# Optimization experiments

Measured on AMD Instinct MI355X. Metric: run time of the kernel, lower is better.

## Reference

```python
"""Hybrid decoder trunk: DEPTH macaron layers, each with parallel gated token mixers.

Per layer l:
  x = x + 0.5 * SwiGLU_1(RMSNorm(x))
  h = RMSNorm(x)
  p = h @ W_in   (one combined projection; columns partitioned among all mixers + branch gates)
  A = sliding-window GQA (window 128, rotary, per-head attention sinks), banded 128-query blocks
  B = multi-scale causal pooling (windows 2/4/8/16 per channel group, mean minus token), per-group linear, per-channel scale
  C = gated linear attention (low-rank data-dependent decay, chunked), per-head RMSNorm, swish output gate
  m = sum_b sigmoid(gate_b(h)) * (branch_b @ W_br_b)      (per-channel gates, one per branch)
  x = x + m @ W_out
  x = x + 0.5 * SwiGLU_2(RMSNorm(x))
out = RMSNorm(x)

Inputs: x (BATCH, SEQ, D_MODEL) float32, positions (BATCH, SEQ) int32, per-layer stacked weights.
Output: (BATCH, SEQ, D_MODEL).
"""
import jax, jax.numpy as jnp
from jax import lax

D_MODEL = 2048
BATCH = 4
SEQ = 2048
DEPTH = 4

ATT_HEADS = 12
ATT_KV_HEADS = 4
HEAD_DIM = 64
WINDOW = 128
ATT_BLOCK = 128
ROPE_THETA = 10000.0
ATT_Q_W = ATT_HEADS * HEAD_DIM
ATT_KV_W = ATT_KV_HEADS * HEAD_DIM
POOL_WINDOWS = (2, 4, 8, 16)
POOL_GROUPS = 4
POOL_GROUP_DIM = 192
POOL_WIDTH = POOL_GROUPS * POOL_GROUP_DIM
GLA_HEADS = 4
GLA_DK = 96
GLA_DV = 192
GLA_QK_W = GLA_HEADS * GLA_DK
GLA_V_W = GLA_HEADS * GLA_DV
GLA_LOWRANK = 16
GLA_TAU = 16.0
GLA_CHUNK = 64
N_BRANCH = 3
D_FF = 5632
EPS = 1e-6
W_IN_COLS = ATT_Q_W + 2 * ATT_KV_W + POOL_WIDTH + 2 * GLA_QK_W + 2 * GLA_V_W + GLA_LOWRANK + N_BRANCH * D_MODEL


def rms_norm(x, g):
    xf = x.astype(jnp.float32)
    y = xf * lax.rsqrt(jnp.mean(xf * xf, axis=-1, keepdims=True) + EPS)
    return (y * g.astype(jnp.float32)).astype(x.dtype)


def swiglu(h, wi, wo):
    a, b = jnp.split(h @ wi, 2, axis=-1)
    return (jax.nn.silu(a) * b) @ wo


def rope(x, positions):
    half = HEAD_DIM // 2
    inv_freq = ROPE_THETA ** (-jnp.arange(half, dtype=jnp.float32) / half)
    ang = positions.astype(jnp.float32)[..., None] * inv_freq
    cos = jnp.cos(ang)[:, :, None, :]
    sin = jnp.sin(ang)[:, :, None, :]
    xf = x.astype(jnp.float32)
    x1, x2 = xf[..., :half], xf[..., half:]
    out = jnp.concatenate([x1 * cos - x2 * sin, x2 * cos + x1 * sin], axis=-1)
    return out.astype(x.dtype)


def sliding_window_sink_attention(q, k, v, sinks):
    B, S, H, Dh = q.shape
    nb = S // ATT_BLOCK
    G = H // ATT_KV_HEADS
    qb = q.reshape(B, nb, ATT_BLOCK, ATT_KV_HEADS, G, Dh)
    kb = k.reshape(B, nb, ATT_BLOCK, ATT_KV_HEADS, Dh)
    vb = v.reshape(B, nb, ATT_BLOCK, ATT_KV_HEADS, Dh)
    pad = ((0, 0), (1, 0), (0, 0), (0, 0), (0, 0))
    kw = jnp.concatenate([jnp.pad(kb, pad)[:, :-1], kb], axis=2)
    vw = jnp.concatenate([jnp.pad(vb, pad)[:, :-1], vb], axis=2)
    s = jnp.einsum('bnqkgd,bnskd->bnkgqs', qb, kw, preferred_element_type=jnp.float32) * (HEAD_DIM ** -0.5)
    qi = jnp.arange(ATT_BLOCK)[:, None]
    si = jnp.arange(2 * ATT_BLOCK)[None, :]
    rel = ATT_BLOCK + qi - si
    band = (rel >= 0) & (rel < WINDOW)
    has_prev = (jnp.arange(nb) > 0)[:, None, None] | (si >= ATT_BLOCK)[None]
    mask = band[None] & has_prev
    s = jnp.where(mask[None, :, None, None], s, -jnp.inf)
    sink = sinks.astype(jnp.float32).reshape(ATT_KV_HEADS, G)[None, None, :, :, None, None]
    sink_col = jnp.broadcast_to(sink, s.shape[:-1] + (1,))
    p = jax.nn.softmax(jnp.concatenate([s, sink_col], axis=-1), axis=-1)[..., :-1]
    o = jnp.einsum('bnkgqs,bnskd->bnqkgd', p.astype(v.dtype), vw)
    return o.reshape(B, S, H * Dh)


def pool_mixer(u, w_pool, pool_scale):
    B, S, _ = u.shape
    uf = u.astype(jnp.float32)
    c = jnp.pad(jnp.cumsum(uf, axis=1), ((0, 0), (1, 0), (0, 0)))
    outs = []
    for gi, w in enumerate(POOL_WINDOWS):
        sl = slice(gi * POOL_GROUP_DIM, (gi + 1) * POOL_GROUP_DIM)
        cg = c[..., sl]
        upper = cg[:, 1:]
        lower = jnp.pad(cg, ((0, 0), (w - 1, 0), (0, 0)))[:, :S]
        cnt = jnp.minimum(jnp.arange(1, S + 1), w).astype(jnp.float32)[None, :, None]
        outs.append((upper - lower) / cnt - uf[..., sl])
    d = jnp.stack(outs, axis=2)
    y = jnp.einsum('bsgc,gcd->bsgd', d, w_pool.astype(jnp.float32)).reshape(B, S, POOL_WIDTH)
    return (y * pool_scale.astype(jnp.float32)).astype(u.dtype)


def gla_chunked(q, k, v, gk):
    B, S, H, dk = q.shape
    dv = v.shape[-1]
    nc = S // GLA_CHUNK

    def to_chunks(a):
        return a.reshape(B, nc, GLA_CHUNK, H, a.shape[-1]).transpose(1, 0, 3, 2, 4)

    q, k, v, gk = to_chunks(q * (GLA_DK ** -0.5)), to_chunks(k), to_chunks(v), to_chunks(gk)
    b = jnp.cumsum(gk, axis=3)
    b_last = b[..., -1:, :]
    q_t = q * jnp.exp(b)
    k_t = k * jnp.exp(-b)
    k_s = k * jnp.exp(b_last - b)
    causal = jnp.tril(jnp.ones((GLA_CHUNK, GLA_CHUNK), dtype=bool))
    a = jnp.where(causal, jnp.einsum('nbhid,nbhjd->nbhij', q_t, k_t), 0.0)
    o_intra = jnp.einsum('nbhij,nbhjv->nbhiv', a, v)

    def step(state, inp):
        qn, kn, vn, decay = inp
        o = jnp.einsum('bhid,bhdv->bhiv', qn, state)
        state = state * decay[:, :, 0, :, None] + jnp.einsum('bhjd,bhjv->bhdv', kn, vn)
        return state, o

    s0 = jnp.zeros((B, H, dk, dv), jnp.float32)
    _, o_inter = lax.scan(step, s0, (q_t, k_s, v, jnp.exp(b_last)))
    o = o_intra + o_inter
    return o.transpose(1, 0, 3, 2, 4).reshape(B, S, H, dv)


def hybrid_mixer(h, positions, w_in, b_gate, att_sinks, w_pool, pool_scale, w_gla_a2, b_gla_a,
                 gla_norm, w_br_att, w_br_pool, w_br_gla, w_out):
    B, S, _ = h.shape
    proj = h @ w_in
    sizes = [ATT_Q_W, ATT_KV_W, ATT_KV_W, POOL_WIDTH, GLA_QK_W, GLA_QK_W, GLA_V_W, GLA_V_W, GLA_LOWRANK]
    points, acc = [], 0
    for sz in sizes:
        acc += sz
        points.append(acc)
    qa, ka, va, pu, qg, kg, vg, og, lr, gate_logits = jnp.split(proj, points, axis=-1)

    qa = rope(qa.reshape(B, S, ATT_HEADS, HEAD_DIM), positions)
    ka = rope(ka.reshape(B, S, ATT_KV_HEADS, HEAD_DIM), positions)
    va = va.reshape(B, S, ATT_KV_HEADS, HEAD_DIM)
    y_att = sliding_window_sink_attention(qa, ka, va, att_sinks)

    y_pool = pool_mixer(pu, w_pool, pool_scale)

    f32 = jnp.float32
    gk = jax.nn.log_sigmoid((lr @ w_gla_a2).astype(f32) + b_gla_a.astype(f32)) / GLA_TAU
    o = gla_chunked(qg.astype(f32).reshape(B, S, GLA_HEADS, GLA_DK),
                    kg.astype(f32).reshape(B, S, GLA_HEADS, GLA_DK),
                    vg.astype(f32).reshape(B, S, GLA_HEADS, GLA_DV),
                    gk.reshape(B, S, GLA_HEADS, GLA_DK))
    o = o * lax.rsqrt(jnp.mean(o * o, axis=-1, keepdims=True) + EPS)
    o = o.reshape(B, S, GLA_V_W) * gla_norm.astype(f32) * jax.nn.silu(og.astype(f32))
    y_gla = o.astype(h.dtype)

    gates = jax.nn.sigmoid(gate_logits.astype(f32) + b_gate.astype(f32)).reshape(B, S, N_BRANCH, D_MODEL)
    merged = (gates[:, :, 0] * (y_att @ w_br_att).astype(f32)
              + gates[:, :, 1] * (y_pool @ w_br_pool).astype(f32)
              + gates[:, :, 2] * (y_gla @ w_br_gla).astype(f32))
    return merged.astype(h.dtype) @ w_out


def setup_inputs(seed: int = 0) -> dict:
    key = jax.random.key(seed)
    ks = jax.random.split(key, 24)
    L, D, F = DEPTH, D_MODEL, D_FF

    def nrm(k, shape, scale):
        return jax.random.normal(k, shape, jnp.float32) * scale

    def gain(k, shape):
        return 1.0 + 0.02 * jax.random.normal(k, shape, jnp.float32)

    offsets = jax.random.randint(ks[1], (BATCH, 1), 0, 4096, dtype=jnp.int32)
    positions = offsets + jnp.arange(SEQ, dtype=jnp.int32)[None, :]
    return {
        "x": jax.random.normal(ks[0], (BATCH, SEQ, D), jnp.float32),
        "positions": positions,
        "norm_ffn1": gain(ks[2], (L, D)),
        "ffn1_wi": nrm(ks[3], (L, D, 2 * F), D ** -0.5),
        "ffn1_wo": nrm(ks[4], (L, F, D), F ** -0.5),
        "norm_mix": gain(ks[5], (L, D)),
        "w_in": nrm(ks[6], (L, D, W_IN_COLS), D ** -0.5),
        "b_gate": nrm(ks[7], (L, N_BRANCH * D), 0.02),
        "att_sinks": nrm(ks[8], (L, ATT_HEADS), 0.5),
        "w_pool": nrm(ks[9], (L, POOL_GROUPS, POOL_GROUP_DIM, POOL_GROUP_DIM), POOL_GROUP_DIM ** -0.5),
        "pool_scale": gain(ks[10], (L, POOL_WIDTH)),
        "w_gla_a2": nrm(ks[11], (L, GLA_LOWRANK, GLA_QK_W), GLA_LOWRANK ** -0.5),
        "b_gla_a": nrm(ks[12], (L, GLA_QK_W), 0.1),
        "gla_norm": gain(ks[13], (L, GLA_V_W)),
        "w_br_att": nrm(ks[14], (L, ATT_Q_W, D), ATT_Q_W ** -0.5),
        "w_br_pool": nrm(ks[15], (L, POOL_WIDTH, D), POOL_WIDTH ** -0.5),
        "w_br_gla": nrm(ks[16], (L, GLA_V_W, D), GLA_V_W ** -0.5),
        "w_out": nrm(ks[17], (L, D, D), D ** -0.5),
        "norm_ffn2": gain(ks[18], (L, D)),
        "ffn2_wi": nrm(ks[19], (L, D, 2 * F), D ** -0.5),
        "ffn2_wo": nrm(ks[20], (L, F, D), F ** -0.5),
        "norm_final": gain(ks[21], (D,)),
    }


def reference(x, positions, norm_ffn1, ffn1_wi, ffn1_wo, norm_mix, w_in, b_gate, att_sinks, w_pool,
              pool_scale, w_gla_a2, b_gla_a, gla_norm, w_br_att, w_br_pool, w_br_gla, w_out,
              norm_ffn2, ffn2_wi, ffn2_wo, norm_final):
    for l in range(DEPTH):
        x = x + 0.5 * swiglu(rms_norm(x, norm_ffn1[l]), ffn1_wi[l], ffn1_wo[l])
        h = rms_norm(x, norm_mix[l])
        x = x + hybrid_mixer(h, positions, w_in[l], b_gate[l], att_sinks[l], w_pool[l], pool_scale[l],
                             w_gla_a2[l], b_gla_a[l], gla_norm[l], w_br_att[l], w_br_pool[l],
                             w_br_gla[l], w_out[l])
        x = x + 0.5 * swiglu(rms_norm(x, norm_ffn2[l]), ffn2_wi[l], ffn2_wo[l])
    return rms_norm(x, norm_final)
```

## Files before the change

### kernel.hip

```cpp
#include <hip/hip_runtime.h>
#include <cstdio>
#include <cstdint>
#include <cmath>
namespace pg8 {
#define PG8_LAS __attribute__((address_space(3)))
typedef unsigned short bf16_t;
typedef short bf16x8 __attribute__((ext_vector_type(8)));
typedef float f32x4 __attribute__((ext_vector_type(4)));
typedef unsigned u32x4 __attribute__((ext_vector_type(4)));
constexpr int BM = 256, BK = 64, HALF = 128, HTB = HALF * BK * 2  , STAGE_BYTES = 8 * HTB, NXCD = 8, WGM = 8;

__host__ __device__ __forceinline__ int lds_byte(int r, int c) { const int st = (r >> 4) * 2 + (c >> 5), rr = r & 15, cc = c & 31, ob = rr * 64 + cc * 2; return st * 1024 + (ob ^ (((ob >> 9) & 1) << 5)); }
__host__ __device__ __forceinline__ void stage_rc(int b, int& R, int& C) { const int st = b / 1024, sb = b % 1024, swz = sb ^ (((sb >> 9) & 1) << 5); R = (st >> 1) * 16 + swz / 64; C = (st & 1) * 32 + (swz % 64) / 2; }
__host__ __device__ __forceinline__ int perm32(int rho) { const int n = rho >> 4, i = rho & 15; return 8 * (i >> 2) + 4 * n + (i & 3); }

__host__ __device__ __forceinline__ size_t blk_off(int r, int c, int C) { return ((size_t)(r >> 6) * (size_t)(C >> 6) + (size_t)(c >> 6)) * 4096 + (size_t)(r & 63) * 64 + (size_t)(c & 63); }
struct Unit { int pm, pn, seg; };
struct Gemm { const bf16_t* A; const bf16_t* Bt; int M, N, K; size_t segA = 0, segB = 0; };

struct StaticOrder {
    int nM, nN, nwg, G, c;
    __host__ __device__ void init(int M, int N, int G_, int c_) { nM = M / BM; nN = N / BM; nwg = nM * nN; G = G_; c = c_; }
    __host__ __device__ bool next(int i, Unit& u) const {
        const long L = (long)i * G + c; if (L >= nwg) return false;
        int wgid = (int)L; { const int q = nwg / NXCD, r = nwg % NXCD, xcd = wgid % NXCD, off = wgid / NXCD; wgid = (xcd < r ? xcd * (q + 1) : r * (q + 1) + (xcd - r) * q) + off; }
        const int nig = WGM * nN, gid = wgid / nig, fm = gid * WGM, gsz = (nM - fm) < WGM ? (nM - fm) : WGM;
        u.pm = fm + ((wgid % nig) % gsz); u.pn = (wgid % nig) / gsz; u.seg = 0; return true;
    }
    __device__ __forceinline__ void a_ready(const Unit&) const {}
    __device__ __forceinline__ void done(const Unit&) const {}
};
// ... 19 lines not shown
#pragma unroll
        for (int ai = 0; ai < 2; ++ai)
#pragma unroll
            for (int m = 0; m < 4; ++m) { const int row = row0 + ai * HALF + m * 16; bf16_t* rowp = O + blk_off(row, hid0, ldo);
                const float rs = rsv[ai][m];
                f32x4 v0, v1;
#pragma unroll
                for (int j = 0; j < 4; ++j) { const float a0 = acc[ai][0][m][0][j] * rs, a1 = acc[ai][0][m][1][j] * rs;
                    v0[j] = a0 * sigmoid_f(a0) * (acc[ai][1][m][0][j] * rs); v1[j] = a1 * sigmoid_f(a1) * (acc[ai][1][m][1][j] * rs); }
                u32x4 w; w.x = cvt_pk_bf16(v0[0], v0[1]); w.y = cvt_pk_bf16(v0[2], v0[3]); w.z = cvt_pk_bf16(v1[0], v1[1]); w.w = cvt_pk_bf16(v1[2], v1[3]);
                *(u32x4*)rowp = w; }
    }
};
struct EpiResid {
    static constexpr bool PERM = true, AFTER_DRAIN = false, SEGMENTED = false;
    bf16_t* xb; unsigned long long* ssq_next; int ldc; float scale;
    __device__ __forceinline__ void operator()(const f32x4 (&acc)[2][2][4][2], const Unit& u, int wr, int wc, int fr, int fq) const {
        const int row0 = u.pm * BM + wr * 64 + fr, col0 = u.pn * BM + wc * 32 + 8 * fq;
#pragma unroll
        for (int ai = 0; ai < 2; ++ai) {
            u32x4 t[4][2];
#pragma unroll
            for (int m = 0; m < 4; ++m)
#pragma unroll
                for (int bj = 0; bj < 2; ++bj) t[m][bj] = *(const u32x4*)(xb + blk_off(row0 + ai * HALF + m * 16, col0 + bj * HALF, ldc));
#pragma unroll
            for (int m = 0; m < 4; ++m) { const int row = row0 + ai * HALF + m * 16; float ss = 0.f;
#pragma unroll
                for (int bj = 0; bj < 2; ++bj) { const u32x4 x = t[m][bj];
                    f32x4 v0 = (f32x4){bf_lo(x.x), bf_hi(x.x), bf_lo(x.y), bf_hi(x.y)} + acc[ai][bj][m][0] * scale, v1 = (f32x4){bf_lo(x.z), bf_hi(x.z), bf_lo(x.w), bf_hi(x.w)} + acc[ai][bj][m][1] * scale;
                    u32x4 w; w.x = cvt_pk_bf16(v0[0], v0[1]); w.y = cvt_pk_bf16(v0[2], v0[3]); w.z = cvt_pk_bf16(v1[0], v1[1]); w.w = cvt_pk_bf16(v1[2], v1[3]);
                    *(u32x4*)(xb + blk_off(row, col0 + bj * HALF, ldc)) = w;
                    ss += (v0[0] * v0[0] + v0[1] * v0[1]) + (v0[2] * v0[2] + v0[3] * v0[3]) + (v1[0] * v1[0] + v1[1] * v1[1]) + (v1[2] * v1[2] + v1[3] * v1[3]); }
                ss += __shfl_xor(ss, 16); ss += __shfl_xor(ss, 32);
                if (fq == 0) atomicAdd(ssq_next + row, (unsigned long long)(ss * 1048576.0f + 0.5f)); } }
    }
};
struct EpiProj {
    static constexpr bool PERM = true, AFTER_DRAIN = false, SEGMENTED = false;
    bf16_t* O; int ldo; const float* bias; int gate_tile0; const unsigned long long* ssq;
    __device__ __forceinline__ void operator()(const f32x4 (&acc)[2][2][4][2], const Unit& u, int wr, int wc, int fr, int fq) const {
        const int row0 = u.pm * BM + wr * 64 + fr, col0 = u.pn * BM + wc * 32 + 8 * fq;
        const bool gate = u.pn >= gate_tile0;
        PG8_LOAD_RSTD(rsv, ssq, row0)
        f32x4 bv[2][2];
#pragma unroll
        for (int bj = 0; bj < 2; ++bj)
#pragma unroll
            for (int n = 0; n < 2; ++n) bv[bj][n] = gate ? *(const f32x4*)(bias + (col0 - gate_tile0 * BM) + bj * HALF + 4 * n) : (f32x4){0.f, 0.f, 0.f, 0.f};
#pragma unroll
        for (int ai = 0; ai < 2; ++ai)
#pragma unroll
            for (int m = 0; m < 4; ++m) { const int row = row0 + ai * HALF + m * 16; bf16_t* rowp = O + (size_t)row * ldo + col0;
                const float rs = rsv[ai][m];
#pragma unroll
                for (int bj = 0; bj < 2; ++bj) { f32x4 v0 = acc[ai][bj][m][0] * rs + bv[bj][0], v1 = acc[ai][bj][m][1] * rs + bv[bj][1];
                    if (gate) {
#pragma unroll
                        for (int j = 0; j < 4; ++j) { v0[j] = sigmoid_f(v0[j]); v1[j] = sigmoid_f(v1[j]); } }
                    u32x4 w; w.x = cvt_pk_bf16(v0[0], v0[1]); w.y = cvt_pk_bf16(v0[2], v0[3]); w.z = cvt_pk_bf16(v1[0], v1[1]); w.w = cvt_pk_bf16(v1[2], v1[3]);
                    *(u32x4*)(rowp + bj * HALF) = w; } }
    }
};
struct EpiMergeSeg {
    static constexpr bool PERM = true, AFTER_DRAIN = false, SEGMENTED = true;
    const bf16_t* gate; int ldg; int gseg; bf16_t* outb; int ldc;
    __device__ __forceinline__ bool run(f32x4 (&acc)[2][2][4][2], const Unit& u, int wr, int wc, int fr, int fq) const {
        const int row0 = u.pm * BM + wr * 64 + fr, col0 = u.pn * BM + wc * 32 + 8 * fq;
        const bf16_t* gs = gate + (size_t)u.seg * gseg; const bool last = u.seg == 2;
// ... 10 lines not shown
#pragma unroll
                for (int bj = 0; bj < 2; ++bj) { const u32x4 a = ga[m][bj], b = gb[m][bj];
                    float f[8] = {bf_lo(a.x), bf_hi(a.x), bf_lo(a.y), bf_hi(a.y), bf_lo(a.z), bf_hi(a.z), bf_lo(a.w), bf_hi(a.w)};
                    if (!last) { const float d[8] = {bf_lo(b.x), bf_hi(b.x), bf_lo(b.y), bf_hi(b.y), bf_lo(b.z), bf_hi(b.z), bf_lo(b.w), bf_hi(b.w)};
#pragma unroll
                        for (int j = 0; j < 8; ++j) f[j] *= __builtin_amdgcn_rcpf(fmaxf(d[j], 1e-20f)); }
                    f32x4 v0 = acc[ai][bj][m][0], v1 = acc[ai][bj][m][1];
                    v0[0] *= f[0]; v0[1] *= f[1]; v0[2] *= f[2]; v0[3] *= f[3]; v1[0] *= f[4]; v1[1] *= f[5]; v1[2] *= f[6]; v1[3] *= f[7];
                    acc[ai][bj][m][0] = v0; acc[ai][bj][m][1] = v1;
                    if (last) { u32x4 w; w.x = cvt_pk_bf16(v0[0], v0[1]); w.y = cvt_pk_bf16(v0[2], v0[3]); w.z = cvt_pk_bf16(v1[0], v1[1]); w.w = cvt_pk_bf16(v1[2], v1[3]);
                        *(u32x4*)(outb + blk_off(row0 + ai * HALF + m * 16, col0 + bj * HALF, ldc)) = w; } } }
        return last;
    }
};

template <class Epi, class Sched, bool ALIGN_EPI = false, bool SP2 = false>
__device__ __forceinline__ void gemm_phase(PG8_LAS unsigned char* lds, const Gemm g, const Sched& S, const Epi& E) {
    int tid_o = threadIdx.x; asm volatile("" : "+v"(tid_o));
    const int tid = tid_o, wid = __builtin_amdgcn_readfirstlane(tid >> 6), lane = tid & 63, wr = wid >> 2, wc = wid & 3, fr = lane & 15, fq = lane >> 4;
    const int K = g.K, nt = K / BK;
    unsigned voffA[2], voffB[2];
#pragma unroll
    for (int i = 0; i < 2; ++i) { int R, C; stage_rc(tid * 16 + i * 8192, R, C); const int Rb = Epi::PERM ? ((R & ~31) + perm32(R & 31)) : R;
        voffA[i] = (unsigned)((R >> 6) * (K >> 6) * 4096 + (R & 63) * 64 + C) * 2u; voffB[i] = (unsigned)((Rb >> 6) * (K >> 6) * 4096 + (Rb & 63) * 64 + C) * 2u; }
    const size_t kstep = (size_t)8192;
    const size_t hstep = (size_t)2 * (K >> 6) * 8192;
    const size_t tstep = 2 * hstep;
    const unsigned ldsw = (unsigned)wid * 1024u;
    const int aoff = lds_byte(wr * 64 + fr, fq * 8), boff = lds_byte(wc * 32 + fr, fq * 8);
#define PG8_SA(b, h) (((b) * 2 + (h)) * HTB)
#define PG8_SB(b, h) ((4 + (b) * 2 + (h)) * HTB)
#define PG8_STAGE(bufoff, gbase, voff) do { _Pragma("unroll") for (int _i = 0; _i < 2; ++_i) \
        __builtin_amdgcn_global_load_lds((const unsigned*)((const char*)(gbase) + (voff)[_i]), (PG8_LAS unsigned*)(lds + (bufoff) + ldsw + _i * 8192), 16, 0, 0); } while (0)
#define PG8_LDA(dst, b, h) do { _Pragma("unroll") for (int m = 0; m < 4; ++m) _Pragma("unroll") for (int k = 0; k < 2; ++k) dst[m][k] = *(const PG8_LAS bf16x8*)(lds + PG8_SA(b, h) + aoff + m * 2048 + k * 1024); } while (0)
#define PG8_LDB(dst, b, h) do { _Pragma("unroll") for (int n = 0; n < 2; ++n) _Pragma("unroll") for (int k = 0; k < 2; ++k) dst[n][k] = *(const PG8_LAS bf16x8*)(lds + PG8_SB(b, h) + boff + n * 2048 + k * 1024); } while (0)
#define PG8_MMA(ai, bj, At, Bt) do { __builtin_amdgcn_s_setprio(1); _Pragma("unroll") for (int m = 0; m < 4; ++m) _Pragma("unroll") for (int n = 0; n < 2; ++n) _Pragma("unroll") for (int k = 0; k < 2; ++k) \
        acc[ai][bj][m][n] = __builtin_amdgcn_mfma_f32_16x16x32_bf16(Bt[n][k], At[m][k], acc[ai][bj][m][n], 0, 0, 0); __builtin_amdgcn_s_setprio(0); } while (0)
#define PG8_WAIT_V(n) asm volatile("s_waitcnt vmcnt(" #n ")" ::: "memory")
#define PG8_WAIT_L(n) asm volatile("s_waitcnt lgkmcnt(" #n ")" ::: "memory")
#define PG8_BAR __builtin_amdgcn_s_barrier()
#define PG8_SCHED __builtin_amdgcn_sched_barrier(0)
    Unit cur, nxt; int ui = 0;
    if (!S.next(0, cur)) return;
    f32x4 acc[2][2][4][2];
#pragma unroll
    for (int a = 0; a < 2; ++a)
#pragma unroll
        for (int b = 0; b < 2; ++b)
#pragma unroll
            for (int m = 0; m < 4; ++m)
#pragma unroll
                for (int n = 0; n < 2; ++n) acc[a][b][m][n] = (f32x4){0.f, 0.f, 0.f, 0.f};
    bf16x8 At[4][2], B0[2][2], B1[2][2];
    const char* cA = (const char*)g.A + (size_t)cur.pm * tstep + (size_t)cur.seg * g.segA; const char* cB = (const char*)g.Bt + (size_t)cur.pn * tstep + (size_t)cur.seg * g.segB;
    S.a_ready(cur);
    if constexpr (SP2) {
        PG8_STAGE(PG8_SB(0, 0), cB, voffB); PG8_STAGE(PG8_SB(0, 1), cB + hstep, voffB); PG8_STAGE(PG8_SA(0, 0), cA, voffA); PG8_STAGE(PG8_SA(0, 1), cA + hstep, voffA);
        if (wr == 1) PG8_BAR;
        PG8_WAIT_V(2); PG8_BAR;
        PG8_STAGE(PG8_SB(1, 0), cB + kstep, voffB); PG8_STAGE(PG8_SA(1, 0), cA + kstep, voffA); PG8_STAGE(PG8_SB(1, 1), cB + hstep + kstep, voffB);
        PG8_WAIT_V(6); PG8_BAR;
    } else {
        PG8_STAGE(PG8_SB(0, 0), cB, voffB); PG8_STAGE(PG8_SA(0, 0), cA, voffA); PG8_STAGE(PG8_SB(0, 1), cB + hstep, voffB); PG8_STAGE(PG8_SA(0, 1), cA + hstep, voffA);
        if (wr == 1) PG8_BAR;
        PG8_WAIT_V(4); PG8_BAR;
        PG8_STAGE(PG8_SB(1, 0), cB + kstep, voffB); PG8_STAGE(PG8_SA(1, 0), cA + kstep, voffA); PG8_STAGE(PG8_SB(1, 1), cB + hstep + kstep, voffB);
        PG8_WAIT_V(6); PG8_BAR;
    }
// ... 25 lines not shown
            PG8_STAGE(PG8_SB(0, 1), b2 + hstep, voffB);
            PG8_WAIT_V(6); PG8_BAR; PG8_MMA(1, 1, At, B1); PG8_BAR;
            PG8_LDB(B0, 1, 0); PG8_SCHED; PG8_LDA(At, 1, 0); PG8_STAGE(PG8_SA(0, 1), a2 + hstep, voffA);
            PG8_WAIT_L(8); PG8_BAR; PG8_WAIT_L(0); PG8_MMA(0, 0, At, B0); PG8_BAR; PG8_SCHED;
            PG8_LDB(B1, 1, 1); PG8_STAGE(PG8_SB(1, 0), b3, voffB);
            PG8_BAR; PG8_WAIT_L(0); PG8_MMA(0, 1, At, B1); PG8_BAR;
            PG8_LDA(At, 1, 1); PG8_STAGE(PG8_SA(1, 0), a3, voffA);
            PG8_BAR; PG8_WAIT_L(0); PG8_MMA(1, 0, At, B0); PG8_BAR; PG8_SCHED;
            PG8_STAGE(PG8_SB(1, 1), b3 + hstep, voffB);
            PG8_WAIT_V(6); PG8_BAR; PG8_MMA(1, 1, At, B1); PG8_BAR;
            }
        }
        if constexpr (ALIGN_EPI) { if (wr == 0) PG8_BAR; }
        bool zero_acc = true;
        if constexpr (Epi::SEGMENTED) { zero_acc = E.run(acc, cur, wr, wc, fr, fq); S.done(cur); }
        else if constexpr (!Epi::AFTER_DRAIN) { E(acc, cur, wr, wc, fr, fq); S.done(cur); }
        if (!has_next) break;
        if (zero_acc) {
#pragma unroll
        for (int a = 0; a < 2; ++a)
#pragma unroll
            for (int b = 0; b < 2; ++b)
#pragma unroll
                for (int m = 0; m < 4; ++m)
#pragma unroll
                    for (int n = 0; n < 2; ++n) acc[a][b][m][n] = (f32x4){0.f, 0.f, 0.f, 0.f};
        }
        cur = nxt; cA = nA; cB = nB; ++ui;
        if constexpr (ALIGN_EPI) { if (wr == 1) PG8_BAR; }
    }
    PG8_WAIT_V(0);
// ... 126 lines not shown
            XB_SPIN(xb_ld(&bar[XB_XGEN(bx_)]) == gen, bar);
            __builtin_amdgcn_fence(__ATOMIC_ACQUIRE, "agent");
            asm volatile("s_waitcnt vmcnt(0)" ::: "memory");
        }
    }
    __syncthreads();
}


template <int MAP> __device__ __forceinline__ int map_row(int n) {
    if (MAP == 1) { const int isb = n >= DFF ? 1 : 0; const int h = n - isb * DFF; return (h >> 7) * 256 + isb * 128 + (h & 127); }
    if (MAP == 2) return n < 4368 ? n : n + 240;
    return n;
}
struct TrJob { const float* W; bf16* WT; const float* gain; int K, N, map; };
__device__ __forceinline__ int map_row_rt(int map, int n) { return map == 1 ? map_row<1>(n) : (map == 2 ? map_row<2>(n) : n); }
__device__ __forceinline__ void tr_load(const TrJob& jb, int tile, int tid, f32x4 (&v)[8][2], int& k0, int& n0) {
    const int nblk = (jb.N + 127) / 128, kt = tile / nblk, nt = tile - kt * nblk; k0 = 256 * kt; n0 = 128 * nt;
    const int c4 = (tid & 15) + 16 * ((tid >> 6) & 1), rp = ((tid >> 4) & 3) + 4 * (tid >> 7);
    int col = n0 + 4 * c4; col = col < jb.N - 4 ? col : jb.N - 4;
    const float* wp = jb.W + (size_t)(k0 + 2 * rp) * jb.N + col;
#pragma unroll
    for (int i = 0; i < 8; ++i) { v[i][0] = *(const f32x4*)(wp + (size_t)(32 * i) * jb.N); v[i][1] = *(const f32x4*)(wp + (size_t)(32 * i + 1) * jb.N); }
    if (jb.gain) {
#pragma unroll
        for (int i = 0; i < 8; ++i) { const float ga = jb.gain[k0 + 32 * i + 2 * rp], gb = jb.gain[k0 + 32 * i + 2 * rp + 1]; v[i][0] = v[i][0] * ga; v[i][1] = v[i][1] * gb; } }
}
__device__ __forceinline__ void tr_to_lds(LAS unsigned* T, int tid, const f32x4 (&v)[8][2]) {
    const int c4 = (tid & 15) + 16 * ((tid >> 6) & 1), rp = ((tid >> 4) & 3) + 4 * (tid >> 7);
#pragma unroll
    for (int i = 0; i < 8; ++i)
#pragma unroll
        for (int j = 0; j < 4; ++j) T[(4 * c4 + j) * 132 + 16 * i + rp] = pk2(v[i][0][j], v[i][1][j]);
}
__device__ __forceinline__ void tr_store(const TrJob& jb, const LAS unsigned* T, int tid, int k0, int n0) {
    const int w = tid >> 6, lane = tid & 63, c = 8 * (w >> 1) + (lane & 7), nb = 64 * (w & 1) + (lane >> 3);
#pragma unroll
    for (int j = 0; j < 8; ++j) { const int n = nb + 8 * j; const v4u o = *(const LAS v4u*)(T + n * 132 + 4 * c);
        if (n0 + n < jb.N) *(v4u*)(jb.WT + pg8::blk_off(map_row_rt(jb.map, n0 + n), k0 + 8 * c, jb.K)) = o; }
}

struct Args { const void* in[22]; float* out; unsigned char* ws; };

constexpr int TL_WI1 = 0, TL_WO1 = 704, TL_WIN = 1056, TL_BRA = 1720, TL_BRP = 1768, TL_BRG = 1816, TL_WOUT = 1864, TL_WI2 = 1992, TL_WO2 = 2696, TL_LAYER = 3048, TL_ALL = DEPTH * TL_LAYER;
constexpr int CW_CLAIM = 8192;
__device__ __forceinline__ void conv_job(const Args& A, int T, TrJob& jb, int& t) {
    const int l = T / TL_LAYER, r = T - l * TL_LAYER;
    unsigned char* wl = A.ws + WS_W + (size_t)l * LW_END;
    if (r < TL_WO1)       { jb = TrJob{(const float*)A.in[3] + (size_t)l * DM * NWI, (bf16*)(wl + LW_WI1), (const float*)A.in[2] + (size_t)l * DM, DM, NWI, 1}; t = r; }
    else if (r < TL_WIN)  { jb = TrJob{(const float*)A.in[4] + (size_t)l * DFF * DM, (bf16*)(wl + LW_WO1), nullptr, DFF, DM, 0}; t = r - TL_WO1; }
    else if (r < TL_BRA)  { jb = TrJob{(const float*)A.in[6] + (size_t)l * DM * NPROJ_SRC, (bf16*)(wl + LW_WIN), (const float*)A.in[5] + (size_t)l * DM, DM, NPROJ_SRC, 2}; t = r - TL_WIN; }
    else if (r < TL_BRP)  { jb = TrJob{(const float*)A.in[14] + (size_t)l * BRW * DM, (bf16*)(wl + LW_WBR), nullptr, BRW, DM, 0}; t = r - TL_BRA; }
    else if (r < TL_BRG)  { jb = TrJob{(const float*)A.in[15] + (size_t)l * BRW * DM, (bf16*)(wl + LW_WBR) + (size_t)DM * BRW, nullptr, BRW, DM, 0}; t = r - TL_BRP; }
    else if (r < TL_WOUT) { jb = TrJob{(const float*)A.in[16] + (size_t)l * BRW * DM, (bf16*)(wl + LW_WBR) + (size_t)2 * DM * BRW, nullptr, BRW, DM, 0}; t = r - TL_BRG; }
    else if (r < TL_WI2)  { jb = TrJob{(const float*)A.in[17] + (size_t)l * DM * DM, (bf16*)(wl + LW_WOUT), nullptr, DM, DM, 0}; t = r - TL_WOUT; }
    else if (r < TL_WO2)  { jb = TrJob{(const float*)A.in[19] + (size_t)l * DM * NWI, (bf16*)(wl + LW_WI2), (const float*)A.in[18] + (size_t)l * DM, DM, NWI, 1}; t = r - TL_WI2; }
    else                  { jb = TrJob{(const float*)A.in[20] + (size_t)l * DFF * DM, (bf16*)(wl + LW_WO2), nullptr, DFF, DM, 0}; t = r - TL_WO2; }
}
__device__ __forceinline__ void conv_claim(unsigned* ctr, volatile LAS unsigned* slot, int limit, int extra) {
    unsigned T = 0xffffffffu; const unsigned cur = __hip_atomic_load(ctr, __ATOMIC_RELAXED, __HIP_MEMORY_SCOPE_AGENT);
    const bool need = (int)cur < limit, opt = !need && extra > 0 && (int)cur < TL_ALL;
    if (need || opt) T = __hip_atomic_fetch_add(ctr, 1u, __ATOMIC_RELAXED, __HIP_MEMORY_SCOPE_AGENT);
    if (T != 0xffffffffu && (int)T >= TL_ALL) T = 0xffffffffu;
    slot[0] = T; slot[1] = need ? 0u : 1u;
}
__device__ __forceinline__ void conv_until(const Args& A, LAS unsigned char* lds, int limit, int extra) {
    unsigned* ctr = (unsigned*)(A.ws + WS_CTL) + CW_CLAIM; volatile LAS unsigned* slot = (volatile LAS unsigned*)(lds + MISC_OFF) + 16;
    LAS unsigned* Tl = (LAS unsigned*)(lds + RING_OFF);
    if (limit > TL_ALL) limit = TL_ALL;
    int tid = threadIdx.x; asm volatile("" : "+v"(tid));
    if (tid == 0) conv_claim(ctr, slot, limit, extra);
    __syncthreads();
    unsigned T = slot[0]; if (slot[1]) --extra;
    __syncthreads();
    if (T == 0xffffffffu) return;
    f32x4 v[8][2]; TrJob jb; int t, k0, n0;
    conv_job(A, (int)T, jb, t); tr_load(jb, t, tid, v, k0, n0);
#pragma unroll 1
    for (;;) {
        tr_to_lds(Tl, tid, v);
        if (tid == 0) conv_claim(ctr, slot, limit, extra);
        __syncthreads();
        const unsigned Tn = slot[0]; if (slot[1]) --extra;
        const TrJob cj = jb; const int ck0 = k0, cn0 = n0;
        if (Tn != 0xffffffffu) { conv_job(A, (int)Tn, jb, t); tr_load(jb, t, tid, v, k0, n0); }
        tr_store(cj, Tl, tid, ck0, cn0);
        __syncthreads();
        if (Tn == 0xffffffffu) break;
    }
}

__device__ __forceinline__ void p0_prologue(const Args& A, LAS unsigned char* lds, int gw, int NGW, int wave, int lane) {
    for (int i = gw * 64 + lane; i < DEPTH * 240 * DM / 8; i += NGW * 64) { const int l = i / (240 * DM / 8), j = i - l * (240 * DM / 8);
        *(v4u*)((bf16*)(A.ws + WS_W + (size_t)l * LW_END + LW_WIN) + pg8::blk_off(4368 + (j >> 8), 8 * (j & 255), DM)) = (v4u){0u, 0u, 0u, 0u}; }
    { const float* x = (const float*)A.in[0]; bf16* XB = (bf16*)(A.ws + WS_H); unsigned long long* ssq0 = (unsigned long long*)(A.ws + WS_CTL + CTL_SSQ);
      for (int r = gw; r < NTOK; r += NGW) { const f32x4* xr = (const f32x4*)(x + (size_t)r * DM); float sq = 0.f;
// ... 382 lines not shown
    xcd_barrier(bar);

#pragma unroll 1
    for (int step = 0; step < 3 * DEPTH; ++step) {
        const int l = step / 3, kind = step - 3 * l;
        unsigned char* wl = ws + WS_W + (size_t)l * LW_END;
        const unsigned long long* ssq = (const unsigned long long*)(ws + WS_CTL + CTL_SSQ) + (size_t)step * NTOK; unsigned long long* ssq_next = (unsigned long long*)(ws + WS_CTL + CTL_SSQ) + (size_t)(step + 1) * NTOK;
        if (kind != 1) {
            { pg8::Gemm g{H, (const bf16*)(wl + (kind == 0 ? LW_WI1 : LW_WI2)), NTOK, NWI, DM}; pg8::StaticOrder S; S.init(NTOK, NWI, G, bx);
              pg8::EpiSwiglu E{ACT, DFF, ssq};
              pg8::gemm_phase<pg8::EpiSwiglu, pg8::StaticOrder, true, true>(lds + RING_OFF, g, S, E); }
            { const int rem1 = ((NTOK / 256) * (NWI / 256)) % G;
              conv_until(A, lds, l * TL_LAYER + (kind == 0 ? TL_WIN : TL_LAYER), (rem1 != 0 && bx >= rem1) ? 3 : 0); }
            xcd_barrier(bar);
        } else {
            const int nunits = (NTOK / 256) * (NPROJ / 256), nfull = nunits / G, rem = nunits - nfull * G;
#pragma unroll 1
            for (int part = 0; part < 2; ++part) {
                pg8::Gemm g{H, (const bf16*)(wl + LW_WIN), NTOK, NPROJ, DM}; pg8::RangeOrder S; S.init(NTOK, NPROJ, G, bx); S.i0 = part ? nfull : 0; S.n = part ? 1 : nfull;
                pg8::EpiProj E{PROJ, NPROJ, (const float*)A.in[7] + (size_t)l * 6144, GATE_TILE0, ssq};
                pg8::gemm_phase<pg8::EpiProj, pg8::RangeOrder, true, true>(lds + RING_OFF, g, S, E);
                if (part == 0) xcd_barrier(bar);
            }
            if (bx >= rem) { const int mb = bx - rem, ms = G - rem;
                if ((ms & 3) == 0) pool_units(lds, PROJ, (const bf16*)(ws + WS_WPT) + (size_t)l * 4 * 192 * 192, Y + (size_t)NTOK * BRW, mb, ms, 512);
                else for (int u = mb; u < 512; u += ms) pool_units(lds, PROJ, (const bf16*)(ws + WS_WPT) + (size_t)l * 4 * 192 * 192, Y + (size_t)NTOK * BRW, u, 512, 512);
                gla_pre_items(lds, PROJ, (const float*)A.in[11] + (size_t)l * 16 * 384, (const float*)A.in[12] + l * 384, ws + WS_GPRE, mb, ms, 512); }
            xcd_barrier(bar);
            if (G > 96) { if (bx < 48) gla_scan_unit(lds, ws + WS_GPRE, GO, bx);
                          else for (int u = bx - 48; u < 256; u += G - 48) att_unit(lds, PROJ, COS, SIN, (const float*)A.in[8] + l * 12, Y, u); }
            else { for (int u = bx; u < 48; u += G) gla_scan_unit(lds, ws + WS_GPRE, GO, u);
                   for (int u = bx; u < 256; u += G) att_unit(lds, PROJ, COS, SIN, (const float*)A.in[8] + l * 12, Y, u); }
            conv_until(A, lds, l * TL_LAYER + TL_WI2, (G > 96 && bx >= 48) ? 2 : 0);
            xcd_barrier(bar);
            { int t_ = threadIdx.x; asm volatile("" : "+v"(t_)); gla_norm_phase(GO, PROJ, (const float*)A.in[13] + l * 768, Y + (size_t)2 * NTOK * BRW, bx * NWAVES + __builtin_amdgcn_readfirstlane(t_ >> 6), G * NWAVES, t_ & 63); }
            xcd_barrier(bar);
            { pg8::Gemm g{Y, (const bf16*)(wl + LW_WBR), NTOK, DM, BRW, (size_t)NTOK * BRW * 2, (size_t)DM * BRW * 2}; pg8::SegOrder S; S.init(NTOK, DM, G, bx); S.nseg = 3;
              pg8::EpiMergeSeg E{PROJ + C_GATE, NPROJ, DM, MB, DM};
              pg8::gemm_phase<pg8::EpiMergeSeg, pg8::SegOrder, true, true>(lds + RING_OFF, g, S, E); }
            xcd_barrier(bar);
        }
        { const bf16* Ap = (kind == 1) ? (const bf16*)MB : (const bf16*)ACT; const int Kd = (kind == 1) ? DM : DFF;
          const bf16* Bp = (const bf16*)(wl + (kind == 0 ? LW_WO1 : (kind == 1 ? LW_WOUT : LW_WO2)));
          pg8::Gemm g{Ap, Bp, NTOK, DM, Kd}; pg8::StaticOrder S; S.init(NTOK, DM, G, bx);
          pg8::EpiResid E{H, ssq_next, DM, kind == 1 ? 1.0f : 0.5f};
          pg8::gemm_phase<pg8::EpiResid, pg8::StaticOrder, true, true>(lds + RING_OFF, g, S, E); }
        conv_until(A, lds, l * TL_LAYER + (kind == 0 ? TL_BRA : (kind == 1 ? TL_WO2 : TL_LAYER + TL_WO1)), 0);
        xcd_barrier(bar);
    }
    { int t_ = threadIdx.x; asm volatile("" : "+v"(t_)); final_phase(H, (const unsigned long long*)(ws + WS_CTL + CTL_SSQ) + (size_t)12 * NTOK, (const float*)A.in[21], A.out, bx * NWAVES + __builtin_amdgcn_readfirstlane(t_ >> 6), G * NWAVES, t_ & 63); }
}

extern "C" void kernel_launch(void* const* d_in, const int* in_sizes, int n_in, void* d_out, int out_size, void* d_ws, size_t ws_size, hipStream_t stream) {
    static int grid = 0;
    if (grid == 0) {
        if (n_in != 22 || in_sizes[0] != NTOK * DM || out_size != NTOK * DM || ws_size < WS_END) {
            fprintf(stderr, "kernel_launch: unexpected shapes (n_in %d, in0 %d, out %d, ws %zu < %zu); nothing launched\n", n_in, n_in > 0 ? in_sizes[0] : -1, out_size, ws_size, (size_t)WS_END); grid = -1; return; }
        int dev = 0, cus = 0, per_cu = 0;
        if (hipGetDevice(&dev) != hipSuccess || hipDeviceGetAttribute(&cus, hipDeviceAttributeMultiprocessorCount, dev) != hipSuccess) { grid = -1; return; }
        if (hipFuncSetAttribute((const void*)mega_fwd, hipFuncAttributeMaxDynamicSharedMemorySize, LDS_BYTES) != hipSuccess) { fprintf(stderr, "kernel_launch: hipFuncSetAttribute failed\n"); grid = -1; return; }
// ... 11 lines not shown
```

Baseline: 6.567 ms.

## Run gate columns of mixer input projection as FP8 MFMA with fused quantization

The gate portion (6144 columns) of the combined W_in projection now runs as an FP8 GEMM using the scaled 16x16x128 f8f6f4 MFMA. The FFN1 residual epilogue writes an FP8 copy of x (scaled by 8), and the weight-transpose step emits an FP8 copy of the gate weights (scaled by 256); the projection epilogue undoes the scaling with 1/2048. The projection phase is also re-split into three parts that overlap bf16 tiles, fp8 tiles and the pool/GLA preprocessing across blocks, and the conversion-claim logic caches the counter value. The aim is to halve the bytes and MFMA work for the largest slice of the projection, at the cost of reduced precision in the branch gate logits and extra FP8 stores in the residual epilogue.

```diff
diff --git a/kernel.hip b/kernel.hip
--- a/kernel.hip
+++ b/kernel.hip
@@ -8,6 +8,8 @@
 typedef short bf16x8 __attribute__((ext_vector_type(8)));
 typedef float f32x4 __attribute__((ext_vector_type(4)));
 typedef unsigned u32x4 __attribute__((ext_vector_type(4)));
+typedef int i32x4 __attribute__((ext_vector_type(4)));
+typedef int i32x8 __attribute__((ext_vector_type(8)));
 constexpr int BM = 256, BK = 64, HALF = 128, HTB = HALF * BK * 2  , STAGE_BYTES = 8 * HTB, NXCD = 8, WGM = 8;
 
 __host__ __device__ __forceinline__ int lds_byte(int r, int c) { const int st = (r >> 4) * 2 + (c >> 5), rr = r & 15, cc = c & 31, ob = rr * 64 + cc * 2; return st * 1024 + (ob ^ (((ob >> 9) & 1) << 5)); }
@@ -15,6 +17,10 @@
 __host__ __device__ __forceinline__ int perm32(int rho) { const int n = rho >> 4, i = rho & 15; return 8 * (i >> 2) + 4 * n + (i & 3); }
 
 __host__ __device__ __forceinline__ size_t blk_off(int r, int c, int C) { return ((size_t)(r >> 6) * (size_t)(C >> 6) + (size_t)(c >> 6)) * 4096 + (size_t)(r & 63) * 64 + (size_t)(c & 63); }
+__host__ __device__ __forceinline__ size_t blk8_off(int r, int c, int Cb) { return ((size_t)(r >> 6) * (size_t)(Cb >> 7) + (size_t)(c >> 7)) * 8192 + (size_t)(r & 63) * 128 + (size_t)(c & 127); }
+__device__ __forceinline__ unsigned cvt_pk4_fp8(float a, float b, float c, float d) {
+    a = __builtin_amdgcn_fmed3f(a, -448.f, 448.f); b = __builtin_amdgcn_fmed3f(b, -448.f, 448.f); c = __builtin_amdgcn_fmed3f(c, -448.f, 448.f); d = __builtin_amdgcn_fmed3f(d, -448.f, 448.f);
+    int p = __builtin_amdgcn_cvt_pk_fp8_f32(a, b, 0, false); p = __builtin_amdgcn_cvt_pk_fp8_f32(c, d, p, true); return (unsigned)p; }
 struct Unit { int pm, pn, seg; };
 struct Gemm { const bf16_t* A; const bf16_t* Bt; int M, N, K; size_t segA = 0, segB = 0; };
 
@@ -64,7 +70,7 @@
 };
 struct EpiResid {
     static constexpr bool PERM = true, AFTER_DRAIN = false, SEGMENTED = false;
-    bf16_t* xb; unsigned long long* ssq_next; int ldc; float scale;
+    bf16_t* xb; unsigned long long* ssq_next; int ldc; float scale; unsigned char* x8;
     __device__ __forceinline__ void operator()(const f32x4 (&acc)[2][2][4][2], const Unit& u, int wr, int wc, int fr, int fq) const {
         const int row0 = u.pm * BM + wr * 64 + fr, col0 = u.pn * BM + wc * 32 + 8 * fq;
 #pragma unroll
@@ -81,6 +87,8 @@
                     f32x4 v0 = (f32x4){bf_lo(x.x), bf_hi(x.x), bf_lo(x.y), bf_hi(x.y)} + acc[ai][bj][m][0] * scale, v1 = (f32x4){bf_lo(x.z), bf_hi(x.z), bf_lo(x.w), bf_hi(x.w)} + acc[ai][bj][m][1] * scale;
                     u32x4 w; w.x = cvt_pk_bf16(v0[0], v0[1]); w.y = cvt_pk_bf16(v0[2], v0[3]); w.z = cvt_pk_bf16(v1[0], v1[1]); w.w = cvt_pk_bf16(v1[2], v1[3]);
                     *(u32x4*)(xb + blk_off(row, col0 + bj * HALF, ldc)) = w;
+                    if (x8) { typedef unsigned v2u_ __attribute__((ext_vector_type(2))); v2u_ q; q.x = cvt_pk4_fp8(v0[0] * 8.f, v0[1] * 8.f, v0[2] * 8.f, v0[3] * 8.f); q.y = cvt_pk4_fp8(v1[0] * 8.f, v1[1] * 8.f, v1[2] * 8.f, v1[3] * 8.f);
+                        *(v2u_*)(x8 + blk8_off(row, col0 + bj * HALF, ldc)) = q; }
                     ss += (v0[0] * v0[0] + v0[1] * v0[1]) + (v0[2] * v0[2] + v0[3] * v0[3]) + (v1[0] * v1[0] + v1[1] * v1[1]) + (v1[2] * v1[2] + v1[3] * v1[3]); }
                 ss += __shfl_xor(ss, 16); ss += __shfl_xor(ss, 32);
                 if (fq == 0) atomicAdd(ssq_next + row, (unsigned long long)(ss * 1048576.0f + 0.5f)); } }
@@ -88,7 +96,7 @@
 };
 struct EpiProj {
     static constexpr bool PERM = true, AFTER_DRAIN = false, SEGMENTED = false;
-    bf16_t* O; int ldo; const float* bias; int gate_tile0; const unsigned long long* ssq;
+    bf16_t* O; int ldo; const float* bias; int gate_tile0; const unsigned long long* ssq; float dsc;
     __device__ __forceinline__ void operator()(const f32x4 (&acc)[2][2][4][2], const Unit& u, int wr, int wc, int fr, int fq) const {
         const int row0 = u.pm * BM + wr * 64 + fr, col0 = u.pn * BM + wc * 32 + 8 * fq;
         const bool gate = u.pn >= gate_tile0;
@@ -102,7 +110,7 @@
         for (int ai = 0; ai < 2; ++ai)
 #pragma unroll
             for (int m = 0; m < 4; ++m) { const int row = row0 + ai * HALF + m * 16; bf16_t* rowp = O + (size_t)row * ldo + col0;
-                const float rs = rsv[ai][m];
+                const float rs = rsv[ai][m] * dsc;
 #pragma unroll
                 for (int bj = 0; bj < 2; ++bj) { f32x4 v0 = acc[ai][bj][m][0] * rs + bv[bj][0], v1 = acc[ai][bj][m][1] * rs + bv[bj][1];
                     if (gate) {
@@ -143,7 +151,7 @@
     }
 };
 
-template <class Epi, class Sched, bool ALIGN_EPI = false, bool SP2 = false>
+template <class Epi, class Sched, bool ALIGN_EPI = false, bool SP2 = false, bool F8 = false>
 __device__ __forceinline__ void gemm_phase(PG8_LAS unsigned char* lds, const Gemm g, const Sched& S, const Epi& E) {
     int tid_o = threadIdx.x; asm volatile("" : "+v"(tid_o));
     const int tid = tid_o, wid = __builtin_amdgcn_readfirstlane(tid >> 6), lane = tid & 63, wr = wid >> 2, wc = wid & 3, fr = lane & 15, fq = lane >> 4;
@@ -155,16 +163,23 @@
     const size_t kstep = (size_t)8192;
     const size_t hstep = (size_t)2 * (K >> 6) * 8192;
     const size_t tstep = 2 * hstep;
+    const unsigned ldsu = (unsigned)(size_t)lds;
     const unsigned ldsw = (unsigned)wid * 1024u;
     const int aoff = lds_byte(wr * 64 + fr, fq * 8), boff = lds_byte(wc * 32 + fr, fq * 8);
 #define PG8_SA(b, h) (((b) * 2 + (h)) * HTB)
 #define PG8_SB(b, h) ((4 + (b) * 2 + (h)) * HTB)
-#define PG8_STAGE(bufoff, gbase, voff) do { _Pragma("unroll") for (int _i = 0; _i < 2; ++_i) \
-        __builtin_amdgcn_global_load_lds((const unsigned*)((const char*)(gbase) + (voff)[_i]), (PG8_LAS unsigned*)(lds + (bufoff) + ldsw + _i * 8192), 16, 0, 0); } while (0)
-#define PG8_LDA(dst, b, h) do { _Pragma("unroll") for (int m = 0; m < 4; ++m) _Pragma("unroll") for (int k = 0; k < 2; ++k) dst[m][k] = *(const PG8_LAS bf16x8*)(lds + PG8_SA(b, h) + aoff + m * 2048 + k * 1024); } while (0)
-#define PG8_LDB(dst, b, h) do { _Pragma("unroll") for (int n = 0; n < 2; ++n) _Pragma("unroll") for (int k = 0; k < 2; ++k) dst[n][k] = *(const PG8_LAS bf16x8*)(lds + PG8_SB(b, h) + boff + n * 2048 + k * 1024); } while (0)
-#define PG8_MMA(ai, bj, At, Bt) do { __builtin_amdgcn_s_setprio(1); _Pragma("unroll") for (int m = 0; m < 4; ++m) _Pragma("unroll") for (int n = 0; n < 2; ++n) _Pragma("unroll") for (int k = 0; k < 2; ++k) \
-        acc[ai][bj][m][n] = __builtin_amdgcn_mfma_f32_16x16x32_bf16(Bt[n][k], At[m][k], acc[ai][bj][m][n], 0, 0, 0); __builtin_amdgcn_s_setprio(0); } while (0)
+#define PG8_STAGE(bufoff, gbase, voff) do { _Pragma("unroll") for (int _i = 0; _i < 2; ++_i) { \
+        if constexpr (F8) { const unsigned m0v_ = ldsu + (unsigned)(bufoff) + ldsw + (unsigned)_i * 8192u; const char* gb_ = (const char*)(gbase); \
+            asm volatile("s_mov_b32 m0, %0\n\ts_nop 0\n\tglobal_load_lds_dwordx4 %1, %2" :: "s"(m0v_), "v"((voff)[_i]), "s"(gb_) : "memory", "m0"); } \
+        else __builtin_amdgcn_global_load_lds((const unsigned*)((const char*)(gbase) + (voff)[_i]), (PG8_LAS unsigned*)(lds + (bufoff) + ldsw + _i * 8192), 16, 0, 0); } } while (0)
+#define PG8_LDA(dst, b, h) do { if constexpr (F8) { _Pragma("unroll") for (int m = 0; m < 4; ++m) { dst##8[m].lo = *(const PG8_LAS i32x4*)(lds + PG8_SA(b, h) + aoff + m * 2048); dst##8[m].hi = *(const PG8_LAS i32x4*)(lds + PG8_SA(b, h) + aoff + m * 2048 + 1024); } } \
+    else { _Pragma("unroll") for (int m = 0; m < 4; ++m) _Pragma("unroll") for (int k = 0; k < 2; ++k) dst[m][k] = *(const PG8_LAS bf16x8*)(lds + PG8_SA(b, h) + aoff + m * 2048 + k * 1024); } } while (0)
+#define PG8_LDB(dst, b, h) do { if constexpr (F8) { _Pragma("unroll") for (int n = 0; n < 2; ++n) { dst##8[n].lo = *(const PG8_LAS i32x4*)(lds + PG8_SB(b, h) + boff + n * 2048); dst##8[n].hi = *(const PG8_LAS i32x4*)(lds + PG8_SB(b, h) + boff + n * 2048 + 1024); } } \
+    else { _Pragma("unroll") for (int n = 0; n < 2; ++n) _Pragma("unroll") for (int k = 0; k < 2; ++k) dst[n][k] = *(const PG8_LAS bf16x8*)(lds + PG8_SB(b, h) + boff + n * 2048 + k * 1024); } } while (0)
+#define PG8_MMA(ai, bj, At, Bt) do { __builtin_amdgcn_s_setprio(1); if constexpr (F8) { _Pragma("unroll") for (int m = 0; m < 4; ++m) _Pragma("unroll") for (int n = 0; n < 2; ++n) \
+        acc[ai][bj][m][n] = __builtin_amdgcn_mfma_scale_f32_16x16x128_f8f6f4(Bt##8[n], At##8[m], acc[ai][bj][m][n], 0, 0, 0, 0x7f7f7f7f, 0, 0x7f7f7f7f); } \
+    else { _Pragma("unroll") for (int m = 0; m < 4; ++m) _Pragma("unroll") for (int n = 0; n < 2; ++n) _Pragma("unroll") for (int k = 0; k < 2; ++k) \
+        acc[ai][bj][m][n] = __builtin_amdgcn_mfma_f32_16x16x32_bf16(Bt[n][k], At[m][k], acc[ai][bj][m][n], 0, 0, 0); } __builtin_amdgcn_s_setprio(0); } while (0)
 #define PG8_WAIT_V(n) asm volatile("s_waitcnt vmcnt(" #n ")" ::: "memory")
 #define PG8_WAIT_L(n) asm volatile("s_waitcnt lgkmcnt(" #n ")" ::: "memory")
 #define PG8_BAR __builtin_amdgcn_s_barrier()
@@ -180,7 +195,7 @@
             for (int m = 0; m < 4; ++m)
 #pragma unroll
                 for (int n = 0; n < 2; ++n) acc[a][b][m][n] = (f32x4){0.f, 0.f, 0.f, 0.f};
-    bf16x8 At[4][2], B0[2][2], B1[2][2];
+    bf16x8 At[4][2], B0[2][2], B1[2][2]; i32x8 At8[4], B08[2], B18[2];
     const char* cA = (const char*)g.A + (size_t)cur.pm * tstep + (size_t)cur.seg * g.segA; const char* cB = (const char*)g.Bt + (size_t)cur.pn * tstep + (size_t)cur.seg * g.segB;
     S.a_ready(cur);
     if constexpr (SP2) {
@@ -236,7 +251,11 @@
         if constexpr (ALIGN_EPI) { if (wr == 0) PG8_BAR; }
         bool zero_acc = true;
         if constexpr (Epi::SEGMENTED) { zero_acc = E.run(acc, cur, wr, wc, fr, fq); S.done(cur); }
-        else if constexpr (!Epi::AFTER_DRAIN) { E(acc, cur, wr, wc, fr, fq); S.done(cur); }
+        else if constexpr (!Epi::AFTER_DRAIN) {
+            if constexpr (F8) { int t2 = threadIdx.x; asm volatile("" : "+v"(t2));
+                const int w2 = __builtin_amdgcn_readfirstlane(t2 >> 6); E(acc, cur, w2 >> 2, w2 & 3, t2 & 15, (t2 & 63) >> 4); }
+            else E(acc, cur, wr, wc, fr, fq);
+            S.done(cur); }
         if (!has_next) break;
         if (zero_acc) {
 #pragma unroll
@@ -393,6 +412,8 @@
     return n;
 }
 struct TrJob { const float* W; bf16* WT; const float* gain; int K, N, map; };
+constexpr int GATE_SRC0 = 4368;
+constexpr size_t WIN8_OFF = (size_t)C_GATE * DM * 2;
 __device__ __forceinline__ int map_row_rt(int map, int n) { return map == 1 ? map_row<1>(n) : (map == 2 ? map_row<2>(n) : n); }
 __device__ __forceinline__ void tr_load(const TrJob& jb, int tile, int tid, f32x4 (&v)[8][2], int& k0, int& n0) {
     const int nblk = (jb.N + 127) / 128, kt = tile / nblk, nt = tile - kt * nblk; k0 = 256 * kt; n0 = 128 * nt;
@@ -416,7 +437,12 @@
     const int w = tid >> 6, lane = tid & 63, c = 8 * (w >> 1) + (lane & 7), nb = 64 * (w & 1) + (lane >> 3);
 #pragma unroll
     for (int j = 0; j < 8; ++j) { const int n = nb + 8 * j; const v4u o = *(const LAS v4u*)(T + n * 132 + 4 * c);
-        if (n0 + n < jb.N) *(v4u*)(jb.WT + pg8::blk_off(map_row_rt(jb.map, n0 + n), k0 + 8 * c, jb.K)) = o; }
+        if (n0 + n < jb.N) {
+            if (jb.map == 2 && n0 + n >= GATE_SRC0) {
+                typedef unsigned v2u_ __attribute__((ext_vector_type(2))); v2u_ q;
+                q.x = pg8::cvt_pk4_fp8(bflo(o.x) * 256.f, bfhi(o.x) * 256.f, bflo(o.y) * 256.f, bfhi(o.y) * 256.f); q.y = pg8::cvt_pk4_fp8(bflo(o.z) * 256.f, bfhi(o.z) * 256.f, bflo(o.w) * 256.f, bfhi(o.w) * 256.f);
+                *(v2u_*)((unsigned char*)jb.WT + WIN8_OFF + pg8::blk8_off(n0 + n - GATE_SRC0, k0 + 8 * c, jb.K)) = q; }
+            else *(v4u*)(jb.WT + pg8::blk_off(map_row_rt(jb.map, n0 + n), k0 + 8 * c, jb.K)) = o; } }
 }
 
 struct Args { const void* in[22]; float* out; unsigned char* ws; };
@@ -436,19 +462,21 @@
     else if (r < TL_WO2)  { jb = TrJob{(const float*)A.in[19] + (size_t)l * DM * NWI, (bf16*)(wl + LW_WI2), (const float*)A.in[18] + (size_t)l * DM, DM, NWI, 1}; t = r - TL_WI2; }
     else                  { jb = TrJob{(const float*)A.in[20] + (size_t)l * DFF * DM, (bf16*)(wl + LW_WO2), nullptr, DFF, DM, 0}; t = r - TL_WO2; }
 }
-__device__ __forceinline__ void conv_claim(unsigned* ctr, volatile LAS unsigned* slot, int limit, int extra) {
-    unsigned T = 0xffffffffu; const unsigned cur = __hip_atomic_load(ctr, __ATOMIC_RELAXED, __HIP_MEMORY_SCOPE_AGENT);
-    const bool need = (int)cur < limit, opt = !need && extra > 0 && (int)cur < TL_ALL;
-    if (need || opt) T = __hip_atomic_fetch_add(ctr, 1u, __ATOMIC_RELAXED, __HIP_MEMORY_SCOPE_AGENT);
-    if (T != 0xffffffffu && (int)T >= TL_ALL) T = 0xffffffffu;
+__device__ __forceinline__ unsigned conv_claim(unsigned* ctr, volatile LAS unsigned* slot, int limit, int extra, unsigned known, bool peek) {
+    if (peek) known = __hip_atomic_load(ctr, __ATOMIC_RELAXED, __HIP_MEMORY_SCOPE_AGENT);
+    const bool need = (int)known < limit, opt = !need && extra > 0 && (int)known < TL_ALL;
+    unsigned T = 0xffffffffu;
+    if (need || opt) { T = __hip_atomic_fetch_add(ctr, 1u, __ATOMIC_RELAXED, __HIP_MEMORY_SCOPE_AGENT); known = T + 1u; if ((int)T >= TL_ALL) T = 0xffffffffu; }
     slot[0] = T; slot[1] = need ? 0u : 1u;
+    return known;
 }
 __device__ __forceinline__ void conv_until(const Args& A, LAS unsigned char* lds, int limit, int extra) {
     unsigned* ctr = (unsigned*)(A.ws + WS_CTL) + CW_CLAIM; volatile LAS unsigned* slot = (volatile LAS unsigned*)(lds + MISC_OFF) + 16;
     LAS unsigned* Tl = (LAS unsigned*)(lds + RING_OFF);
     if (limit > TL_ALL) limit = TL_ALL;
     int tid = threadIdx.x; asm volatile("" : "+v"(tid));
-    if (tid == 0) conv_claim(ctr, slot, limit, extra);
+    unsigned known = 0u;
+    if (tid == 0) known = conv_claim(ctr, slot, limit, extra, 0u, true);
     __syncthreads();
     unsigned T = slot[0]; if (slot[1]) --extra;
     __syncthreads();
@@ -458,7 +486,7 @@
 #pragma unroll 1
     for (;;) {
         tr_to_lds(Tl, tid, v);
-        if (tid == 0) conv_claim(ctr, slot, limit, extra);
+        if (tid == 0) known = conv_claim(ctr, slot, limit, extra, known, false);
         __syncthreads();
         const unsigned Tn = slot[0]; if (slot[1]) --extra;
         const TrJob cj = jb; const int ck0 = k0, cn0 = n0;
@@ -871,24 +899,32 @@
               conv_until(A, lds, l * TL_LAYER + (kind == 0 ? TL_WIN : TL_LAYER), (rem1 != 0 && bx >= rem1) ? 3 : 0); }
             xcd_barrier(bar);
         } else {
-            const int nunits = (NTOK / 256) * (NPROJ / 256), nfull = nunits / G, rem = nunits - nfull * G;
+            const bool std256 = (G == 256);
+            unsigned char* XB8 = ws + WS_X;
 #pragma unroll 1
-            for (int part = 0; part < 2; ++part) {
-                pg8::Gemm g{H, (const bf16*)(wl + LW_WIN), NTOK, NPROJ, DM}; pg8::RangeOrder S; S.init(NTOK, NPROJ, G, bx); S.i0 = part ? nfull : 0; S.n = part ? 1 : nfull;
-                pg8::EpiProj E{PROJ, NPROJ, (const float*)A.in[7] + (size_t)l * 6144, GATE_TILE0, ssq};
-                pg8::gemm_phase<pg8::EpiProj, pg8::RangeOrder, true, true>(lds + RING_OFF, g, S, E);
-                if (part == 0) xcd_barrier(bar);
+            for (int part = 0; part < 3; ++part) {
+                bool do16, do8; int i16, n16, g8, c8, i8, n8;
+                if (std256) { do16 = part == 0 || (part == 1 && bx < 64); i16 = part ? 2 : 0; n16 = part ? 1 : 2;
+                              do8 = (part == 1 && bx >= 64) || (part == 2 && bx < 128); g8 = part == 1 ? 192 : 128; c8 = part == 1 ? bx - 64 : bx; i8 = part == 1 ? 0 : 3; n8 = part == 1 ? 2 : 3; }
+                else { do16 = part == 0; i16 = 0; n16 = 1 << 20; do8 = part == 1; g8 = G; c8 = bx; i8 = 0; n8 = 1 << 20; }
+                if (do16) { pg8::Gemm g{H, (const bf16*)(wl + LW_WIN), NTOK, C_GATE, DM}; pg8::RangeOrder S; S.init(NTOK, C_GATE, G, bx); S.i0 = i16; S.n = n16;
+                    pg8::EpiProj E{PROJ, NPROJ, (const float*)A.in[7] + (size_t)l * 6144, 1 << 20, ssq, 1.0f};
+                    pg8::gemm_phase<pg8::EpiProj, pg8::RangeOrder, true, true>(lds + RING_OFF, g, S, E); }
+                if (do8) { pg8::Gemm g{(const bf16*)XB8, (const bf16*)(wl + LW_WIN + WIN8_OFF), NTOK, 6144, DM / 2}; pg8::RangeOrder S; S.init(NTOK, 6144, g8, c8); S.i0 = i8; S.n = n8;
+                    pg8::EpiProj E{PROJ + C_GATE, NPROJ, (const float*)A.in[7] + (size_t)l * 6144, 0, ssq, 1.0f / 2048.0f};
+                    pg8::gemm_phase<pg8::EpiProj, pg8::RangeOrder, true, true, true>(lds + RING_OFF, g, S, E); }
+                if (part == 1) xcd_barrier(bar);
+                if (part == 2 && (!std256 || bx >= 128)) { const int mb = std256 ? bx - 128 : bx, ms = std256 ? 128 : G;
+                    if ((ms & 3) == 0) pool_units(lds, PROJ, (const bf16*)(ws + WS_WPT) + (size_t)l * 4 * 192 * 192, Y + (size_t)NTOK * BRW, mb, ms, 512);
+                    else for (int u = mb; u < 512; u += ms) pool_units(lds, PROJ, (const bf16*)(ws + WS_WPT) + (size_t)l * 4 * 192 * 192, Y + (size_t)NTOK * BRW, u, 512, 512);
+                    gla_pre_items(lds, PROJ, (const float*)A.in[11] + (size_t)l * 16 * 384, (const float*)A.in[12] + l * 384, ws + WS_GPRE, mb, ms, 512); }
             }
-            if (bx >= rem) { const int mb = bx - rem, ms = G - rem;
-                if ((ms & 3) == 0) pool_units(lds, PROJ, (const bf16*)(ws + WS_WPT) + (size_t)l * 4 * 192 * 192, Y + (size_t)NTOK * BRW, mb, ms, 512);
-                else for (int u = mb; u < 512; u += ms) pool_units(lds, PROJ, (const bf16*)(ws + WS_WPT) + (size_t)l * 4 * 192 * 192, Y + (size_t)NTOK * BRW, u, 512, 512);
-                gla_pre_items(lds, PROJ, (const float*)A.in[11] + (size_t)l * 16 * 384, (const float*)A.in[12] + l * 384, ws + WS_GPRE, mb, ms, 512); }
             xcd_barrier(bar);
             if (G > 96) { if (bx < 48) gla_scan_unit(lds, ws + WS_GPRE, GO, bx);
                           else for (int u = bx - 48; u < 256; u += G - 48) att_unit(lds, PROJ, COS, SIN, (const float*)A.in[8] + l * 12, Y, u); }
             else { for (int u = bx; u < 48; u += G) gla_scan_unit(lds, ws + WS_GPRE, GO, u);
                    for (int u = bx; u < 256; u += G) att_unit(lds, PROJ, COS, SIN, (const float*)A.in[8] + l * 12, Y, u); }
-            conv_until(A, lds, l * TL_LAYER + TL_WI2, (G > 96 && bx >= 48) ? 2 : 0);
+            conv_until(A, lds, l * TL_LAYER + TL_WI2, (G > 96 && bx >= 48) ? ((bx - 48) + (G - 48) < 256 ? 1 : 3) : 0);
             xcd_barrier(bar);
             { int t_ = threadIdx.x; asm volatile("" : "+v"(t_)); gla_norm_phase(GO, PROJ, (const float*)A.in[13] + l * 768, Y + (size_t)2 * NTOK * BRW, bx * NWAVES + __builtin_amdgcn_readfirstlane(t_ >> 6), G * NWAVES, t_ & 63); }
             xcd_barrier(bar);
@@ -900,7 +936,7 @@
         { const bf16* Ap = (kind == 1) ? (const bf16*)MB : (const bf16*)ACT; const int Kd = (kind == 1) ? DM : DFF;
           const bf16* Bp = (const bf16*)(wl + (kind == 0 ? LW_WO1 : (kind == 1 ? LW_WOUT : LW_WO2)));
           pg8::Gemm g{Ap, Bp, NTOK, DM, Kd}; pg8::StaticOrder S; S.init(NTOK, DM, G, bx);
-          pg8::EpiResid E{H, ssq_next, DM, kind == 1 ? 1.0f : 0.5f};
+          pg8::EpiResid E{H, ssq_next, DM, kind == 1 ? 1.0f : 0.5f, kind == 0 ? ws + WS_X : nullptr};
           pg8::gemm_phase<pg8::EpiResid, pg8::StaticOrder, true, true>(lds + RING_OFF, g, S, E); }
         conv_until(A, lds, l * TL_LAYER + (kind == 0 ? TL_BRA : (kind == 1 ? TL_WO2 : TL_LAYER + TL_WO1)), 0);
         xcd_barrier(bar);
```

Result: faster. 6.305 ms (-4.0%).
